# Performance work log

Measured on AMD Instinct MI355X. Metric: run time of the kernel, lower is better.

## Reference

```python
import math
import jax
import jax.numpy as jnp
from jax import lax

D_MODEL = 2048
BATCH = 2
SEQ = 4096
DEPTH = 4

GRID_W = 64
CTX_LEN = 256
N_MIXERS = 3
N_LAYERS_A = (DEPTH + 2) // N_MIXERS
N_LAYERS_B = (DEPTH + 1) // N_MIXERS
N_LAYERS_C = DEPTH // N_MIXERS
N_MOD = 9
D_FF = 5632
RMS_EPS = 1e-6
NEG_INF = -1e30
CHUNK = 128
A_WIDTH = D_MODEL
A_GROUPS = 16
A_GROUP_DIM = A_WIDTH // A_GROUPS
N_HEADS = 16
HEAD_DIM = D_MODEL // N_HEADS
WIN_H = 8
WIN_W = 16
C_WIDTH = D_MODEL
C_GROUP = 16
C_GROUPS = C_WIDTH // C_GROUP
C_STATE = 64
DT_MIN = 1e-3
DT_MAX = 1e-1


def _rms_norm(x, gain):
    xf = x.astype(jnp.float32)
    xf = xf * lax.rsqrt(jnp.mean(xf * xf, axis=-1, keepdims=True) + RMS_EPS)
    return (xf * gain.astype(jnp.float32)).astype(x.dtype)


def _adaln(cond, w, b):
    m = jax.nn.silu(cond) @ w + b
    return m.reshape(cond.shape[0], N_MOD, D_MODEL)


def _sublayer_in(h, gain, mod, s):
    shift = mod[:, 3 * s, None, :]
    scale = mod[:, 3 * s + 1, None, :]
    return _rms_norm(h, gain) * (1.0 + scale) + shift


def _sublayer_gate(mod, s):
    return mod[:, 3 * s + 2, None, :]


def _swiglu(x, w_gu, w_down):
    g, u = jnp.split(x @ w_gu, 2, axis=-1)
    return (jax.nn.silu(g) * u) @ w_down


def _chunk_gmlp(x, w_in, v_gain, w_s, b_s, w_out):
    bsz, length, _ = x.shape
    u, v = jnp.split(jax.nn.gelu(x @ w_in), 2, axis=-1)
    v = _rms_norm(v, v_gain).reshape(bsz, length // CHUNK, CHUNK, A_GROUPS, A_GROUP_DIM)
    s = jnp.einsum("gpq,bnqgc->bnpgc", w_s, v) + b_s.T[None, None, :, :, None]
    return (u * s.reshape(bsz, length, A_WIDTH)) @ w_out


def _nat_project(h, w_qkv, q_gain, k_gain):
    bsz, length, _ = h.shape
    qkv = (h @ w_qkv).reshape(bsz, length, 3, N_HEADS, HEAD_DIM)
    return _rms_norm(qkv[:, :, 0], q_gain), _rms_norm(qkv[:, :, 1], k_gain), qkv[:, :, 2]


def _neighbourhood_attention(h, hc, w_qkv, q_gain, k_gain, rpb, w_out, ctx_out):
    bsz, length, _ = h.shape
    rows = length // GRID_W
    kh = min(WIN_H, rows)
    scale = HEAD_DIM ** -0.5
    q, k, v = _nat_project(h, w_qkv, q_gain, k_gain)
    qc, kc, vc = _nat_project(hc, w_qkv, q_gain, k_gain)
    grid = (bsz, rows, GRID_W, N_HEADS, HEAD_DIM)
    q, k, v = q.reshape(grid), k.reshape(grid), v.reshape(grid)
    qcol = jnp.arange(GRID_W)[:, None]
    kcol = jnp.arange(GRID_W)[None, :]
    cstart = jnp.clip(qcol - WIN_W // 2, 0, GRID_W - WIN_W)
    col_valid = (kcol >= cstart) & (kcol < cstart + WIN_W)
    dc_idx = jnp.clip(kcol - qcol, 1 - WIN_W, WIN_W - 1) + (WIN_W - 1)
    n_win = kh * GRID_W

    def row_block(r):
        rstart = jnp.clip(r - kh // 2, 0, rows - kh)
        q_r = lax.dynamic_index_in_dim(q, r, axis=1, keepdims=False)
        k_r = lax.dynamic_slice_in_dim(k, rstart, kh, axis=1)
        v_r = lax.dynamic_slice_in_dim(v, rstart, kh, axis=1)
        dr_idx = rstart + jnp.arange(kh) - r + (WIN_H - 1)
        bias = rpb[:, dr_idx[None, :, None], dc_idx[:, None, :]]
        s_win = jnp.einsum("bqhd,bjkhd->bhqjk", q_r, k_r, preferred_element_type=jnp.float32) * scale
        s_win = jnp.where(col_valid[:, None, :], s_win + bias, NEG_INF)
        s_ctx = jnp.einsum("bqhd,bchd->bhqc", q_r, kc, preferred_element_type=jnp.float32) * scale
        p = jax.nn.softmax(jnp.concatenate([s_win.reshape(bsz, N_HEADS, GRID_W, n_win), s_ctx], axis=-1), axis=-1)
        p_win = p[..., :n_win].reshape(bsz, N_HEADS, GRID_W, kh, GRID_W).astype(v.dtype)
        p_ctx = p[..., n_win:].astype(vc.dtype)
        return jnp.einsum("bhqjk,bjkhd->bqhd", p_win, v_r) + jnp.einsum("bhqc,bchd->bqhd", p_ctx, vc)

    o = lax.map(row_block, jnp.arange(rows))
    y = jnp.moveaxis(o, 0, 1).reshape(bsz, length, D_MODEL) @ w_out
    y_ctx = None
    if ctx_out:
        s = jnp.einsum("bqhd,bkhd->bhqk", qc, kc, preferred_element_type=jnp.float32) * scale
        p = jax.nn.softmax(s, axis=-1).astype(vc.dtype)
        y_ctx = jnp.einsum("bhqk,bkhd->bqhd", p, vc).reshape(bsz, hc.shape[1], D_MODEL) @ w_out
    return y, y_ctx


def _ssm_combine(e1, e2):
    a1, b1 = e1
    a2, b2 = e2
    return a1 * a2, a2 * b1 + b2


def _s5_direction(u, uc, a_re, a_im, log_dt, b_re, b_im, c_re, c_im, reverse, ctx_out):
    f32 = jnp.float32
    lam = lax.complex(a_re.astype(f32), a_im.astype(f32))
    dt = jnp.exp(log_dt.astype(f32))[:, None]
    a_bar = jnp.exp(lam * dt)
    b_bar = ((a_bar - 1.0) / lam)[..., None] * lax.complex(b_re.astype(f32), b_im.astype(f32))
    b_bar_re, b_bar_im = jnp.real(b_bar), jnp.imag(b_bar)
    c_re32, c_im32 = c_re.astype(f32), c_im.astype(f32)

    def drive(w):
        wg = w.astype(f32).reshape(w.shape[0], w.shape[1], C_GROUPS, C_GROUP)
        return lax.complex(jnp.einsum("gpc,blgc->blgp", b_bar_re, wg),
                           jnp.einsum("gpc,blgc->blgp", b_bar_im, wg))

    def scan(bu):
        a = jnp.broadcast_to(a_bar, (1,) + bu.shape[1:])
        return lax.associative_scan(_ssm_combine, (a, bu), reverse=reverse, axis=1)[1]

    def readout(hs):
        y = (jnp.einsum("gcp,blgp->blgc", c_re32, jnp.real(hs))
             - jnp.einsum("gcp,blgp->blgc", c_im32, jnp.imag(hs)))
        return y.reshape(hs.shape[0], hs.shape[1], C_WIDTH)

    hs_ctx = scan(drive(uc))
    h0 = hs_ctx[:, 0] if reverse else hs_ctx[:, -1]
    start = -1 if reverse else 0
    bu = drive(u).at[:, start].add(a_bar * h0)
    y = readout(scan(bu))
    y_ctx = readout(hs_ctx) if ctx_out else None
    return y, y_ctx


def _glu(y, w_glu):
    a, g = jnp.split(jax.nn.gelu(y) @ w_glu, 2, axis=-1)
    return a * jax.nn.sigmoid(g)


def _s5_mixer(h, hc, w_in, a_re, a_im, log_dt, b_re, b_im, c_re, c_im, d_skip, w_glu, ctx_out):
    u = h @ w_in
    uc = hc @ w_in
    y = d_skip * u.astype(jnp.float32)
    y_ctx = d_skip * uc.astype(jnp.float32) if ctx_out else None
    for di, rev in enumerate((False, True)):
        yd, yd_ctx = _s5_direction(u, uc, a_re[di], a_im[di], log_dt[di], b_re[di], b_im[di],
                                   c_re[di], c_im[di], rev, ctx_out)
        y = y + yd
        if ctx_out:
            y_ctx = y_ctx + yd_ctx
    out_ctx = _glu(y_ctx, w_glu) if ctx_out else None
    return _glu(y, w_glu), out_ctx


def setup_inputs(seed: int = 0) -> dict:
    key = jax.random.key(seed)
    ks = iter(jax.random.split(key, 40))
    f32 = jnp.float32

    def nrm(shape, s):
        return jax.random.normal(next(ks), shape, f32) * s

    D = D_MODEL
    n_idx = jnp.arange(C_STATE, dtype=f32)
    return {
        "x": nrm((BATCH, SEQ, D), 1.0),
        "c": nrm((BATCH, D), 1.0),
        "ctx": nrm((BATCH, CTX_LEN, D), 1.0),
        "c_ctx": nrm((D,), 1.0),
        "w_ada": nrm((DEPTH, D, N_MOD * D), 0.5 * D ** -0.5),
        "b_ada": nrm((DEPTH, N_MOD * D), 0.02),
        "norm_g": 1.0 + nrm((DEPTH, 3, D), 0.02),
        "ffn_w_gu": nrm((DEPTH, 2, D, 2 * D_FF), D ** -0.5),
        "ffn_w_down": nrm((DEPTH, 2, D_FF, D), D_FF ** -0.5),
        "a_w_in": nrm((N_LAYERS_A, D, 2 * A_WIDTH), D ** -0.5),
        "a_v_gain": 1.0 + nrm((N_LAYERS_A, A_WIDTH), 0.02),
        "a_w_s": nrm((N_LAYERS_A, A_GROUPS, CHUNK, CHUNK), CHUNK ** -0.5),
        "a_b_s": nrm((N_LAYERS_A, A_GROUPS, CHUNK), 0.02),
        "a_w_out": nrm((N_LAYERS_A, A_WIDTH, D), A_WIDTH ** -0.5),
        "b_w_qkv": nrm((N_LAYERS_B, D, 3 * D), D ** -0.5),
        "b_q_gain": 1.0 + nrm((N_LAYERS_B, HEAD_DIM), 0.02),
        "b_k_gain": 1.0 + nrm((N_LAYERS_B, HEAD_DIM), 0.02),
        "b_rpb": nrm((N_LAYERS_B, N_HEADS, 2 * WIN_H - 1, 2 * WIN_W - 1), 0.02),
        "b_w_out": nrm((N_LAYERS_B, D, D), D ** -0.5),
        "c_w_in": nrm((N_LAYERS_C, D, C_WIDTH), D ** -0.5),
        "c_a_re": -0.5 + nrm((N_LAYERS_C, 2, C_GROUPS, C_STATE), 0.01),
        "c_a_im": math.pi * n_idx + nrm((N_LAYERS_C, 2, C_GROUPS, C_STATE), 0.01),
        "c_log_dt": jax.random.uniform(next(ks), (N_LAYERS_C, 2, C_GROUPS), f32,
                                       minval=math.log(DT_MIN), maxval=math.log(DT_MAX)),
        "c_b_re": nrm((N_LAYERS_C, 2, C_GROUPS, C_STATE, C_GROUP), (2 * C_GROUP) ** -0.5),
        "c_b_im": nrm((N_LAYERS_C, 2, C_GROUPS, C_STATE, C_GROUP), (2 * C_GROUP) ** -0.5),
        "c_c_re": nrm((N_LAYERS_C, 2, C_GROUPS, C_GROUP, C_STATE), (2 * C_STATE) ** -0.5),
        "c_c_im": nrm((N_LAYERS_C, 2, C_GROUPS, C_GROUP, C_STATE), (2 * C_STATE) ** -0.5),
        "c_d": nrm((N_LAYERS_C, C_WIDTH), 1.0),
        "c_w_glu": nrm((N_LAYERS_C, C_WIDTH, 2 * D), C_WIDTH ** -0.5),
    }


def reference(x, c, ctx, c_ctx, w_ada, b_ada, norm_g, ffn_w_gu, ffn_w_down,
              a_w_in, a_v_gain, a_w_s, a_b_s, a_w_out,
              b_w_qkv, b_q_gain, b_k_gain, b_rpb, b_w_out,
              c_w_in, c_a_re, c_a_im, c_log_dt, c_b_re, c_b_im, c_c_re, c_c_im, c_d, c_w_glu):
    h, hc = x, ctx
    for i in range(DEPTH):
        kind = i % N_MIXERS
        j = i // N_MIXERS
        last = i == DEPTH - 1
        ctx_in = (not last) or kind != 0
        ctx_out = not last
        mod = _adaln(c, w_ada[i], b_ada[i])
        mod_c = _adaln(c_ctx[None], w_ada[i], b_ada[i])

        h = h + 0.5 * _sublayer_gate(mod, 0) * _swiglu(_sublayer_in(h, norm_g[i, 0], mod, 0),
                                                       ffn_w_gu[i, 0], ffn_w_down[i, 0])
        if ctx_in:
            hc = hc + 0.5 * _sublayer_gate(mod_c, 0) * _swiglu(_sublayer_in(hc, norm_g[i, 0], mod_c, 0),
                                                               ffn_w_gu[i, 0], ffn_w_down[i, 0])
        xin = _sublayer_in(h, norm_g[i, 1], mod, 1)
        if kind == 0:
            y = _chunk_gmlp(xin, a_w_in[j], a_v_gain[j], a_w_s[j], a_b_s[j], a_w_out[j])
            y_c = None
            if ctx_out:
                xin_c = _sublayer_in(hc, norm_g[i, 1], mod_c, 1)
                y_c = _chunk_gmlp(xin_c, a_w_in[j], a_v_gain[j], a_w_s[j], a_b_s[j], a_w_out[j])
        elif kind == 1:
            xin_c = _sublayer_in(hc, norm_g[i, 1], mod_c, 1)
            y, y_c = _neighbourhood_attention(xin, xin_c, b_w_qkv[j], b_q_gain[j], b_k_gain[j],
                                              b_rpb[j], b_w_out[j], ctx_out)
        else:
            xin_c = _sublayer_in(hc, norm_g[i, 1], mod_c, 1)
            y, y_c = _s5_mixer(xin, xin_c, c_w_in[j], c_a_re[j], c_a_im[j], c_log_dt[j],
                               c_b_re[j], c_b_im[j], c_c_re[j], c_c_im[j], c_d[j], c_w_glu[j], ctx_out)
        h = h + _sublayer_gate(mod, 1) * y
        h = h + 0.5 * _sublayer_gate(mod, 2) * _swiglu(_sublayer_in(h, norm_g[i, 2], mod, 2),
                                                       ffn_w_gu[i, 1], ffn_w_down[i, 1])
        if ctx_out:
            hc = hc + _sublayer_gate(mod_c, 1) * y_c
            hc = hc + 0.5 * _sublayer_gate(mod_c, 2) * _swiglu(_sublayer_in(hc, norm_g[i, 2], mod_c, 2),
                                                               ffn_w_gu[i, 1], ffn_w_down[i, 1])
    return h
```

## Files before the change

### kernel.hip

```cpp
#include <hip/hip_runtime.h>
#include <cstdio>
#include <cstdint>
namespace pg8 {
#define PG8_LAS __attribute__((address_space(3)))
typedef unsigned short bf16_t;
typedef short bf16x8 __attribute__((ext_vector_type(8)));
typedef float f32x4 __attribute__((ext_vector_type(4)));
typedef unsigned u32x4 __attribute__((ext_vector_type(4)));
constexpr int BM = 256, BK = 64, HALF = 128, HTB = HALF * BK * 2  , STAGE_BYTES = 8 * HTB, NXCD = 8, WGM = 8;

__host__ __device__ __forceinline__ int lds_byte(int r, int c) { const int st = (r >> 4) * 2 + (c >> 5), rr = r & 15, cc = c & 31, ob = rr * 64 + cc * 2; return st * 1024 + (ob ^ (((ob >> 9) & 1) << 5)); }
__host__ __device__ __forceinline__ void stage_rc(int b, int& R, int& C) { const int st = b / 1024, sb = b % 1024, swz = sb ^ (((sb >> 9) & 1) << 5); R = (st >> 1) * 16 + swz / 64; C = (st & 1) * 32 + (swz % 64) / 2; }
__host__ __device__ __forceinline__ int perm32(int rho) { const int n = rho >> 4, i = rho & 15; return 8 * (i >> 2) + 4 * n + (i & 3); }

struct Unit { int pm, pn; };
struct Gemm { const bf16_t* A; const bf16_t* Bt; int M, N, K; };

struct StaticOrder {
    int nM, nN, nwg, G, c;
    __host__ __device__ void init(int M, int N, int G_, int c_) { nM = M / BM; nN = N / BM; nwg = nM * nN; G = G_; c = c_; }
    __host__ __device__ bool next(int i, Unit& u) const {
        const long L = (long)i * G + c; if (L >= nwg) return false;
        int wgid = (int)L; { const int q = nwg / NXCD, r = nwg % NXCD, xcd = wgid % NXCD, off = wgid / NXCD; wgid = (xcd < r ? xcd * (q + 1) : r * (q + 1) + (xcd - r) * q) + off; }
        const int nig = WGM * nN, gid = wgid / nig, fm = gid * WGM, gsz = (nM - fm) < WGM ? (nM - fm) : WGM;
        u.pm = fm + ((wgid % nig) % gsz); u.pn = (wgid % nig) / gsz; return true;
    }
    __device__ __forceinline__ void a_ready(const Unit&) const {}
    __device__ __forceinline__ void done(const Unit&) const {}
};
__device__ __forceinline__ unsigned cvt_pk_bf16(float lo, float hi) { unsigned r; asm volatile("v_cvt_pk_bf16_f32 %0, %1, %2" : "=v"(r) : "v"(lo), "v"(hi)); return r; }
__device__ __forceinline__ float fsigmoid(float x) { return __builtin_amdgcn_rcpf(1.0f + __builtin_amdgcn_exp2f(-1.44269504f * x)); }
__device__ __forceinline__ float fsilu(float x) { return x * fsigmoid(x); }
__device__ __forceinline__ float fgelu(float x) { return x * fsigmoid(1.5957691216f * (x + 0.044715f * x * x * x)); }
constexpr int ROWS_LAT = 8192, ROWS_ALL = 8704, MODW = 9 * 2048;

struct EpiSwiglu {
    static constexpr bool PERM = true, AFTER_DRAIN = false;
    bf16_t* O; int ldc;
    __device__ __forceinline__ void operator()(const f32x4 (&acc)[2][2][4][2], const Unit& u, int wr, int wc, int fr, int fq) const {
        const int row0 = u.pm * BM + wr * 64 + fr, col0 = u.pn * HALF + wc * 32 + 8 * fq;
#pragma unroll
        for (int ai = 0; ai < 2; ++ai)
#pragma unroll
            for (int m = 0; m < 4; ++m) { bf16_t* rowp = O + (size_t)(row0 + ai * HALF + m * 16) * ldc + col0;
                const f32x4 g0 = acc[ai][0][m][0], g1 = acc[ai][0][m][1], u0 = acc[ai][1][m][0], u1 = acc[ai][1][m][1];
                u32x4 w; w.x = cvt_pk_bf16(fsilu(g0[0]) * u0[0], fsilu(g0[1]) * u0[1]); w.y = cvt_pk_bf16(fsilu(g0[2]) * u0[2], fsilu(g0[3]) * u0[3]);
                w.z = cvt_pk_bf16(fsilu(g1[0]) * u1[0], fsilu(g1[1]) * u1[1]); w.w = cvt_pk_bf16(fsilu(g1[2]) * u1[2], fsilu(g1[3]) * u1[3]);
                *(u32x4*)rowp = w; }
    }
};
struct EpiRes {
    static constexpr bool PERM = false, AFTER_DRAIN = false;
    const float* blat; const float* bctx; float* olat; float* octx; const float* gate; float f;
    __device__ __forceinline__ void operator()(const f32x4 (&acc)[2][2][4][2], const Unit& u, int wr, int wc, int fr, int fq) const {
        const bool isctx = u.pm >= 32; const int cls = isctx ? 2 : (u.pm >> 4);
        const float* base = isctx ? bctx : blat; float* out = isctx ? octx : olat;
        const int row0 = (isctx ? u.pm - 32 : u.pm) * BM + wr * 64 + fr, col0 = u.pn * BM + wc * 32 + 4 * fq;
        const float* gp = gate + cls * MODW + col0;
        f32x4 gv[2][2];
#pragma unroll
        for (int bj = 0; bj < 2; ++bj)
#pragma unroll
            for (int n = 0; n < 2; ++n) gv[bj][n] = *(const f32x4*)(gp + bj * HALF + n * 16) * f;
#pragma unroll
        for (int ai = 0; ai < 2; ++ai)
#pragma unroll
            for (int m = 0; m < 4; ++m) { const size_t off = (size_t)(row0 + ai * HALF + m * 16) * 2048 + col0;
#pragma unroll
                for (int bj = 0; bj < 2; ++bj)
#pragma unroll
                    for (int n = 0; n < 2; ++n) { const f32x4 b = *(const f32x4*)(base + off + bj * HALF + n * 16); *(f32x4*)(out + off + bj * HALF + n * 16) = b + gv[bj][n] * acc[ai][bj][m][n]; } }
    }
};
struct EpiGluRes {
    static constexpr bool PERM = false, AFTER_DRAIN = false;
    const float* blat; const float* bctx; float* olat; float* octx; const float* gate;
    __device__ __forceinline__ void operator()(const f32x4 (&acc)[2][2][4][2], const Unit& u, int wr, int wc, int fr, int fq) const {
        const bool isctx = u.pm >= 32; const int cls = isctx ? 2 : (u.pm >> 4);
        const float* base = isctx ? bctx : blat; float* out = isctx ? octx : olat;
        const int row0 = (isctx ? u.pm - 32 : u.pm) * BM + wr * 64 + fr, col0 = u.pn * HALF + wc * 32 + 4 * fq;
        const float* gp = gate + cls * MODW + col0;
        f32x4 gv[2];
#pragma unroll
        for (int n = 0; n < 2; ++n) gv[n] = *(const f32x4*)(gp + n * 16);
#pragma unroll
        for (int ai = 0; ai < 2; ++ai)
// ... 20 lines not shown
#pragma unroll
                        for (int j = 0; j < 4; ++j) { v0[j] = fgelu(v0[j]); v1[j] = fgelu(v1[j]); } }
                    u32x4 w; w.x = cvt_pk_bf16(v0[0], v0[1]); w.y = cvt_pk_bf16(v0[2], v0[3]); w.z = cvt_pk_bf16(v1[0], v1[1]); w.w = cvt_pk_bf16(v1[2], v1[3]);
                    *(u32x4*)(rowp + bj * HALF) = w;
                    if (MODE != 0) { float s = (v0[0] * v0[0] + v0[1] * v0[1]) + (v0[2] * v0[2] + v0[3] * v0[3]) + (v1[0] * v1[0] + v1[1] * v1[1]) + (v1[2] * v1[2] + v1[3] * v1[3]);
                        if (MODE == 2) { if (u.pn < 16) { s += __shfl_xor(s, 16); s += __shfl_xor(s, 32); if (fq == 0) unsafeAtomicAdd(ss + (size_t)(2 * u.pn + bj) * ROWS_ALL + row, s); } }
                        else s1 += s; } }
                if (MODE == 1) { if (u.pn >= 8) { s1 += __shfl_xor(s1, 16); s1 += __shfl_xor(s1, 32); if (fq == 0) unsafeAtomicAdd(ss + row, s1); } } }
    }
};

template <class Epi, class Sched, bool ALIGN_EPI = false, bool SP2 = false>
__device__ __forceinline__ void gemm_phase(PG8_LAS unsigned char* lds, const Gemm g, const Sched& S, const Epi& E) {
    int tid_l = threadIdx.x; asm volatile("" : "+v"(tid_l));
    const int tid = tid_l, wid = __builtin_amdgcn_readfirstlane(tid >> 6), lane = tid & 63, wr = wid >> 2, wc = wid & 3, fr = lane & 15, fq = lane >> 4;
    const int K = g.K, nt = K / BK;
    unsigned voffA[2], voffB[2];
#pragma unroll
    for (int i = 0; i < 2; ++i) { int R, C; stage_rc(tid * 16 + i * 8192, R, C); const int Rb = Epi::PERM ? ((R & ~31) + perm32(R & 31)) : R;
        voffA[i] = (unsigned)(R * K + C) * 2u; voffB[i] = (unsigned)(Rb * K + C) * 2u; }
    const size_t kstep = (size_t)(BK * 2);
    const size_t hstep = (size_t)HALF * K * 2;
    const size_t tstep = 2 * hstep;
    const unsigned ldsw = (unsigned)wid * 1024u;
    const int aoff = lds_byte(wr * 64 + fr, fq * 8), boff = lds_byte(wc * 32 + fr, fq * 8);
#define PG8_SA(b, h) (((b) * 2 + (h)) * HTB)
#define PG8_SB(b, h) ((4 + (b) * 2 + (h)) * HTB)
#define PG8_STAGE(bufoff, gbase, voff) do { _Pragma("unroll") for (int _i = 0; _i < 2; ++_i) \
        __builtin_amdgcn_global_load_lds((const unsigned*)((const char*)(gbase) + (voff)[_i]), (PG8_LAS unsigned*)(lds + (bufoff) + ldsw + _i * 8192), 16, 0, 0); } while (0)
#define PG8_LDA(dst, b, h) do { _Pragma("unroll") for (int m = 0; m < 4; ++m) _Pragma("unroll") for (int k = 0; k < 2; ++k) dst[m][k] = *(const PG8_LAS bf16x8*)(lds + PG8_SA(b, h) + aoff + m * 2048 + k * 1024); } while (0)
#define PG8_LDB(dst, b, h) do { _Pragma("unroll") for (int n = 0; n < 2; ++n) _Pragma("unroll") for (int k = 0; k < 2; ++k) dst[n][k] = *(const PG8_LAS bf16x8*)(lds + PG8_SB(b, h) + boff + n * 2048 + k * 1024); } while (0)
// ... 3 lines not shown
#define PG8_WAIT_L(n) asm volatile("s_waitcnt lgkmcnt(" #n ")" ::: "memory")
#define PG8_BAR __builtin_amdgcn_s_barrier()
#define PG8_SCHED __builtin_amdgcn_sched_barrier(0)
    Unit cur, nxt; int ui = 0;
    if (!S.next(0, cur)) return;
    f32x4 acc[2][2][4][2];
#pragma unroll
    for (int a = 0; a < 2; ++a)
#pragma unroll
        for (int b = 0; b < 2; ++b)
#pragma unroll
            for (int m = 0; m < 4; ++m)
#pragma unroll
                for (int n = 0; n < 2; ++n) acc[a][b][m][n] = (f32x4){0.f, 0.f, 0.f, 0.f};
    bf16x8 At[4][2], B0[2][2], B1[2][2];
    const char* cA = (const char*)g.A + (size_t)cur.pm * tstep; const char* cB = (const char*)g.Bt + (size_t)cur.pn * tstep;
    S.a_ready(cur);
    if constexpr (SP2) {
        PG8_STAGE(PG8_SB(0, 0), cB, voffB); PG8_STAGE(PG8_SB(0, 1), cB + hstep, voffB); PG8_STAGE(PG8_SA(0, 0), cA, voffA); PG8_STAGE(PG8_SA(0, 1), cA + hstep, voffA);
        if (wr == 1) PG8_BAR;
        PG8_WAIT_V(2); PG8_BAR;
        PG8_STAGE(PG8_SB(1, 0), cB + kstep, voffB); PG8_STAGE(PG8_SA(1, 0), cA + kstep, voffA); PG8_STAGE(PG8_SB(1, 1), cB + hstep + kstep, voffB);
        PG8_WAIT_V(6); PG8_BAR;
    } else {
        PG8_STAGE(PG8_SB(0, 0), cB, voffB); PG8_STAGE(PG8_SA(0, 0), cA, voffA); PG8_STAGE(PG8_SB(0, 1), cB + hstep, voffB); PG8_STAGE(PG8_SA(0, 1), cA + hstep, voffA);
        if (wr == 1) PG8_BAR;
        PG8_WAIT_V(4); PG8_BAR;
        PG8_STAGE(PG8_SB(1, 0), cB + kstep, voffB); PG8_STAGE(PG8_SA(1, 0), cA + kstep, voffA); PG8_STAGE(PG8_SB(1, 1), cB + hstep + kstep, voffB);
        PG8_WAIT_V(6); PG8_BAR;
    }
    for (;;) {
        const bool has_next = S.next(ui + 1, nxt);
        const char* nA = has_next ? (const char*)g.A + (size_t)nxt.pm * tstep : cA; const char* nB = has_next ? (const char*)g.Bt + (size_t)nxt.pn * tstep : cB;
        for (int t = 0; t < nt; t += 2) {
            const bool last = (t == nt - 2);
            const char* a1 = cA + (size_t)(t + 1) * kstep;
            const char* a2 = last ? nA : cA + (size_t)(t + 2) * kstep; const char* b2 = last ? nB : cB + (size_t)(t + 2) * kstep;
            const char* a3 = a2 + kstep; const char* b3 = b2 + kstep;
            if (last && has_next) S.a_ready(nxt);
            if constexpr (SP2) {
            PG8_LDB(B0, 0, 0); PG8_LDB(B1, 0, 1); PG8_SCHED; PG8_LDA(At, 0, 0); PG8_STAGE(PG8_SA(1, 1), a1 + hstep, voffA);
            PG8_WAIT_V(8); PG8_WAIT_L(0); PG8_BAR; PG8_MMA(0, 0, At, B0); PG8_MMA(0, 1, At, B1); PG8_BAR; PG8_SCHED;
            PG8_LDA(At, 0, 1); PG8_STAGE(PG8_SB(0, 0), b2, voffB); PG8_STAGE(PG8_SB(0, 1), b2 + hstep, voffB); PG8_STAGE(PG8_SA(0, 0), a2, voffA);
            PG8_WAIT_V(8); PG8_WAIT_L(0); PG8_BAR; PG8_MMA(1, 0, At, B0); PG8_MMA(1, 1, At, B1); PG8_BAR; PG8_SCHED;
            PG8_LDB(B0, 1, 0); PG8_LDB(B1, 1, 1); PG8_SCHED; PG8_LDA(At, 1, 0); PG8_STAGE(PG8_SA(0, 1), a2 + hstep, voffA);
            PG8_WAIT_V(8); PG8_WAIT_L(0); PG8_BAR; PG8_MMA(0, 0, At, B0); PG8_MMA(0, 1, At, B1); PG8_BAR; PG8_SCHED;
            PG8_LDA(At, 1, 1); PG8_STAGE(PG8_SB(1, 0), b3, voffB); PG8_STAGE(PG8_SB(1, 1), b3 + hstep, voffB); PG8_STAGE(PG8_SA(1, 0), a3, voffA);
            PG8_WAIT_V(8); PG8_WAIT_L(0); PG8_BAR; PG8_MMA(1, 0, At, B0); PG8_MMA(1, 1, At, B1); PG8_BAR; PG8_SCHED;
// ... 122 lines not shown
typedef short b8 __attribute__((ext_vector_type(8)));
typedef unsigned v4u __attribute__((ext_vector_type(4)));
typedef unsigned v2u __attribute__((ext_vector_type(2)));
#define LDS_WAIT() asm volatile("s_waitcnt lgkmcnt(0)" ::: "memory")
#define MFMA32(a, b, c) __builtin_amdgcn_mfma_f32_32x32x16_bf16((a), (b), (c), 0, 0, 0)
#define MFMA16(a, b, c) __builtin_amdgcn_mfma_f32_16x16x32_bf16((a), (b), (c), 0, 0, 0)

using pg8::MODW;
constexpr int NWAVES = 8, NTHR = 512;
constexpr int D = 2048, DFF = 5632, ML = 8192, MC = 512, MT = 8704;
constexpr float RMS_EPS = 1e-6f;
#ifndef MK_ONE_LAUNCH
#define MK_ONE_LAUNCH 1
#endif
constexpr int NPHASES = 42;
#ifndef NO_ATTN
#define NO_ATTN 0
#endif
#ifndef NO_SCAN
#define NO_SCAN 0
#endif
#ifndef NO_SPAT
#define NO_SPAT 0
#endif
#ifndef NO_P0
#define NO_P0 0
#endif

constexpr size_t MiB = 1u << 20;
constexpr size_t WS_CTL = 0;
constexpr size_t WS_VSS = 1 * MiB;
constexpr size_t WS_QKSS = 1 * MiB + 128 * 1024;
constexpr size_t WS_MOD = 3 * MiB;
constexpr size_t ZERO_BYTES = 4 * MiB;
constexpr size_t WS_HC = 4 * MiB;
constexpr size_t WS_XN = 8 * MiB;
constexpr size_t WS_ACT = 42 * MiB;
constexpr size_t WS_Y = 144 * MiB;
constexpr size_t WS_WGU = 280 * MiB, WS_WDN = 632 * MiB, WS_AWIN = 808 * MiB, WS_AWOUT = 840 * MiB, WS_AWS = 856 * MiB;
constexpr size_t WS_BQKV = 857 * MiB, WS_BWO = 881 * MiB, WS_CWIN = 889 * MiB, WS_CGLU = 897 * MiB, WS_END = 913 * MiB;
constexpr int CW_BAR = 4096, BAR_STRIDE = 3584;
static_assert((CW_BAR + 48 * BAR_STRIDE) * 4 <= (int)MiB, "ctl");
constexpr int LDS_BYTES = 147456;
constexpr int MISC_OFF = 131072 + 320;

__device__ __forceinline__ float bf2f(unsigned short b) { return __uint_as_float(((unsigned)b) << 16); }
__device__ __forceinline__ unsigned pk_bf16(float lo, float hi) { return pg8::cvt_pk_bf16(lo, hi); }
__device__ __forceinline__ unsigned pk_bf16_m(float lo, float hi) { unsigned r; asm volatile("v_cvt_pk_bf16_f32 %0, %1, %2\n\ts_nop 1" : "=v"(r) : "v"(lo), "v"(hi)); return r; }
__device__ __forceinline__ float wave_sum(float v) {
#pragma unroll
    for (int o = 1; o < 64; o <<= 1) v += __shfl_xor(v, o);
    return v;
}

#define OPAQUE_V(x) asm volatile("" : "+v"(x))
// ... 8 lines not shown
    LDS_WAIT(); asm volatile("" ::: "memory");
    const int c = lane & 7;
#pragma unroll
    for (int j = 0; j < 4; ++j) { const int n = (lane >> 3) + 8 * j; const LAS float* s = scr + (8 * c) * 33 + n;
        v4u o; o.x = pk_bf16(s[0 * 33], s[1 * 33]); o.y = pk_bf16(s[2 * 33], s[3 * 33]); o.z = pk_bf16(s[4 * 33], s[5 * 33]); o.w = pk_bf16(s[6 * 33], s[7 * 33]);
        *(v4u*)(WT + (size_t)(drow0 + n) * K + k0 + 8 * c) = o; }
    LDS_WAIT(); asm volatile("" ::: "memory");
}
__device__ __forceinline__ void p0_prologue(const Args& a, LAS unsigned char* lds, int gw, int NGW, int tid, int lane, int wave) {
    OPAQUE_V(tid); OPAQUE_V(lane);
    LAS float* sl = (LAS float*)(lds + 73728);
    for (int i = tid; i < 3 * 2048; i += NTHR) { const float v = i < 4096 ? a.in[1][i] : a.in[3][i - 4096]; sl[i] = v / (1.0f + __expf(-v)); }
    __syncthreads();
    LAS float* scr = (LAS float*)(lds + wave * 8704);
    unsigned char* ws = a.ws;
    constexpr int I_ADA = 4 * 72 * 16, I_GU = 32 * 352, I_DN = 88 * 64, I_AIN = 32 * 128, I_SQ = 32 * 64, I_QKV = 32 * 192, I_WS = 256;
    constexpr int NITEMS = I_ADA + 8 * I_GU + 8 * I_DN + 2 * I_AIN + 2 * I_SQ + I_QKV + I_SQ + I_SQ + I_AIN + I_WS;
    for (int it = gw; it < NITEMS; it += NGW) {
        int r = it;
        if (r < I_ADA) {
            const int layer = r / 1152, rr = r - layer * 1152, cb = rr >> 4, ks = rr & 15, n0 = cb * 256 + lane * 4, k0 = ks * 128;
            const float* Wp = a.in[4] + (size_t)layer * 2048 * MODW + (size_t)k0 * MODW + n0;
            v4f a0 = {0.f, 0.f, 0.f, 0.f}, a1 = a0, a2 = a0;
#pragma unroll 8
            for (int k = 0; k < 128; ++k) { const v4f w = *(const v4f*)(Wp + (size_t)k * MODW); a0 += w * sl[k0 + k]; a1 += w * sl[2048 + k0 + k]; a2 += w * sl[4096 + k0 + k]; }
            if (ks == 0) { const v4f bv = *(const v4f*)(a.in[5] + (size_t)layer * MODW + n0); a0 += bv; a1 += bv; a2 += bv; }
            float* mp = (float*)(ws + WS_MOD) + (size_t)layer * 3 * MODW + n0;
#pragma unroll
            for (int j = 0; j < 4; ++j) { unsafeAtomicAdd(mp + j, a0[j]); unsafeAtomicAdd(mp + MODW + j, a1[j]); unsafeAtomicAdd(mp + 2 * MODW + j, a2[j]); }
            continue; }
        r -= I_ADA;
        if (r < 8 * I_GU) { const int f = r / I_GU; tr_item(a.in[7] + (size_t)f * 2048 * 11264, 2048, 11264, (bf16*)(ws + WS_WGU) + (size_t)f * 11264 * 2048, 5632, r - f * I_GU, scr, lane); continue; } r -= 8 * I_GU;
        if (r < 8 * I_DN) { const int f = r / I_DN; tr_item(a.in[8] + (size_t)f * 5632 * 2048, 5632, 2048, (bf16*)(ws + WS_WDN) + (size_t)f * 2048 * 5632, 0, r - f * I_DN, scr, lane); continue; } r -= 8 * I_DN;
        if (r < 2 * I_AIN) { const int j = r / I_AIN; tr_item(a.in[9] + (size_t)j * 2048 * 4096, 2048, 4096, (bf16*)(ws + WS_AWIN) + (size_t)j * 4096 * 2048, 0, r - j * I_AIN, scr, lane); continue; } r -= 2 * I_AIN;
        if (r < 2 * I_SQ) { const int j = r / I_SQ; tr_item(a.in[13] + (size_t)j * 2048 * 2048, 2048, 2048, (bf16*)(ws + WS_AWOUT) + (size_t)j * 2048 * 2048, 0, r - j * I_SQ, scr, lane); continue; } r -= 2 * I_SQ;
        if (r < I_QKV) { tr_item(a.in[14], 2048, 6144, (bf16*)(ws + WS_BQKV), 0, r, scr, lane); continue; } r -= I_QKV;
        if (r < I_SQ) { tr_item(a.in[18], 2048, 2048, (bf16*)(ws + WS_BWO), 0, r, scr, lane); continue; } r -= I_SQ;
        if (r < I_SQ) { tr_item(a.in[19], 2048, 2048, (bf16*)(ws + WS_CWIN), 0, r, scr, lane); continue; } r -= I_SQ;
        if (r < I_AIN) { tr_item(a.in[28], 2048, 4096, (bf16*)(ws + WS_CGLU), 2048, r, scr, lane); continue; } r -= I_AIN;
        { const float* s = a.in[11] + (size_t)r * 2048 + lane * 4; bf16* d = (bf16*)(ws + WS_AWS) + (size_t)r * 2048 + lane * 4;
#pragma unroll
          for (int j = 0; j < 8; ++j) { const v4f v = *(const v4f*)(s + 256 * j); v2u o; o.x = pk_bf16(v[0], v[1]); o.y = pk_bf16(v[2], v[3]); *(v2u*)(d + 256 * j) = o; } }
    }
}

__device__ __forceinline__ void norm_phase(const float* hlat, const float* hctx, const float* gain, const float* modl, int s, bf16* xn, int M, int gw, int NGW, int lane) {
    OPAQUE_V(lane);
    for (int row = gw; row < M; row += NGW) {
        const bool isctx = row >= ML; const int cls = isctx ? 2 : (row >> 12);
        const v4f* xr = (const v4f*)(isctx ? hctx + (size_t)(row - ML) * D : hlat + (size_t)row * D) + lane;
        const v4f* sh = (const v4f*)(modl + cls * MODW + (3 * s) * D) + lane; const v4f* sc = sh + D / 4; const v4f* gn = (const v4f*)gain + lane;
        v4f v[8]; float ss = 0.f;
#pragma unroll
        for (int j = 0; j < 8; ++j) { v[j] = xr[64 * j]; ss += (v[j][0] * v[j][0] + v[j][1] * v[j][1]) + (v[j][2] * v[j][2] + v[j][3] * v[j][3]); }
        const float r = rsqrtf(wave_sum(ss) * (1.0f / D) + RMS_EPS);
        v2u* o = (v2u*)(xn + (size_t)row * D) + lane;
#pragma unroll
        for (int j = 0; j < 8; ++j) { const v4f y = v[j] * r * gn[64 * j] * (sc[64 * j] + 1.0f) + sh[64 * j]; v2u w; w.x = pk_bf16(y[0], y[1]); w.y = pk_bf16(y[2], y[3]); o[64 * j] = w; }
    }
}

__device__ __forceinline__ void spatial_phase(const bf16* uv, const float* vss, const bf16* wsb, const float* vgain, const float* bsg, bf16* su, int nchunk,
                                              LAS unsigned char* lds, int vcu, int G, int tid, int lane, int wave) {
    OPAQUE_V(tid); OPAQUE_V(lane);
    LAS float* rq = (LAS float*)lds;
    const int h = lane >> 5, r32 = lane & 31, cb = wave & 3, pb0 = (wave >> 2) * 2;
    for (int unit = vcu; unit < nchunk * 16; unit += G) {
        const int ch = unit >> 4, g = unit & 15, row0 = ch * 128;
        __syncthreads();
// ... 170 lines not shown
    LAS unsigned char* lds = (LAS unsigned char*)lds_raw;
    volatile LAS unsigned* MISC = (volatile LAS unsigned*)(lds + MISC_OFF);
    const int tid = threadIdx.x, lane = tid & 63, wave = __builtin_amdgcn_readfirstlane(tid >> 6);
    const int G = gridDim.x, bx = blockIdx.x, vcu = (G % 8 == 0) ? (bx % 8) * (G / 8) + bx / 8 : bx;
    const int gw = vcu * NWAVES + wave, NGW = G * NWAVES;
    for (int u = tid; u < (LDS_BYTES - 131072) / 4; u += NTHR) ((LAS unsigned*)(lds + 131072))[u] = 0u;
    __syncthreads();
    unsigned char* ws = a.ws;
    XcdBarrier bar = xcd_barrier_post((unsigned*)(ws + WS_CTL) + CW_BAR + a.li * BAR_STRIDE, MISC + 8);
    const int lo = a.ph_lo, hi = a.ph_hi;
    int pc = 0;
#define PH_IN (lo <= pc && pc < hi)
#define PH_END() do { if (pc + 1 < hi) xcd_barrier(bar); } while (0)
    float* mod = (float*)(ws + WS_MOD); float* hc = (float*)(ws + WS_HC);
    bf16* xn = (bf16*)(ws + WS_XN); bf16* act = (bf16*)(ws + WS_ACT); float* ybuf = (float*)(ws + WS_Y);
    float* vss = (float*)(ws + WS_VSS); float* qkss = (float*)(ws + WS_QKSS);

    if (PH_IN) { if (!NO_P0) p0_prologue(a, lds, gw, NGW, tid, lane, wave); PH_END(); } ++pc;

    for (int f = 0; f < 8; ++f) {
        const int layer = f >> 1, sub = f & 1, kind = layer % 3, M = (layer == 3) ? ML : MT;
        const float* modl = mod + (size_t)layer * 3 * MODW;
        const float* hin_l = (f == 0) ? a.in[0] : (const float*)a.out; const float* hin_c = (f == 0) ? a.in[2] : (const float*)hc;
        if (PH_IN) { norm_phase(hin_l, hin_c, a.in[6] + (size_t)(layer * 3 + 2 * sub) * D, modl, 2 * sub, xn, M, gw, NGW, lane); PH_END(); } ++pc;
        if (PH_IN) { pg8::Gemm g{xn, (const bf16*)(ws + WS_WGU) + (size_t)f * 11264 * 2048, M, 11264, 2048}; pg8::StaticOrder S; S.init(M, 11264, G, bx);
            pg8::EpiSwiglu E{act, DFF}; pg8::gemm_phase<pg8::EpiSwiglu, pg8::StaticOrder, true, true>(lds, g, S, E); PH_END(); } ++pc;
        if (PH_IN) { pg8::Gemm g{act, (const bf16*)(ws + WS_WDN) + (size_t)f * 2048 * 5632, M, 2048, DFF}; pg8::StaticOrder S; S.init(M, 2048, G, bx);
            pg8::EpiRes E{hin_l, hin_c, a.out, hc, modl + (6 * sub + 2) * D, 0.5f}; pg8::gemm_phase<pg8::EpiRes, pg8::StaticOrder, true, true>(lds, g, S, E); PH_END(); } ++pc;
        if (sub == 0) {
            const int j = layer / 3;
            if (PH_IN) { norm_phase(a.out, hc, a.in[6] + (size_t)(layer * 3 + 1) * D, modl, 1, xn, M, gw, NGW, lane); PH_END(); } ++pc;
            if (kind == 0) {
                if (PH_IN) { pg8::Gemm g{xn, (const bf16*)(ws + WS_AWIN) + (size_t)j * 4096 * 2048, M, 4096, 2048}; pg8::StaticOrder S; S.init(M, 4096, G, bx);
                    pg8::EpiBf<1> E{act, 4096, vss + (size_t)j * MT}; pg8::gemm_phase<pg8::EpiBf<1>, pg8::StaticOrder, true, true>(lds, g, S, E); PH_END(); } ++pc;
                if (PH_IN) { if (!NO_SPAT) spatial_phase(act, vss + (size_t)j * MT, (const bf16*)(ws + WS_AWS) + (size_t)j * 16 * 128 * 128, a.in[10] + (size_t)j * D, a.in[12] + (size_t)j * 16 * 128, xn, M / 128, lds, vcu, G, tid, lane, wave); PH_END(); } ++pc;
            } else if (kind == 1) {
                if (PH_IN) { pg8::Gemm g{xn, (const bf16*)(ws + WS_BQKV), M, 6144, 2048}; pg8::StaticOrder S; S.init(M, 6144, G, bx);
                    pg8::EpiBf<2> E{act, 6144, qkss}; pg8::gemm_phase<pg8::EpiBf<2>, pg8::StaticOrder, true, true>(lds, g, S, E); PH_END(); } ++pc;
                if (PH_IN) { if (!NO_ATTN) attn_phase(act, qkss, a.in[15], a.in[16], a.in[17], xn, gw, NGW, lane); PH_END(); } ++pc;
            } else {
                if (PH_IN) { pg8::Gemm g{xn, (const bf16*)(ws + WS_CWIN), M, 2048, 2048}; pg8::StaticOrder S; S.init(M, 2048, G, bx);
                    pg8::EpiBf<0> E{act, 2048, nullptr}; pg8::gemm_phase<pg8::EpiBf<0>, pg8::StaticOrder, true, true>(lds, g, S, E); PH_END(); } ++pc;
                if (PH_IN) { if (!NO_SCAN) scan_phase(act, a.in[20], a.in[21], a.in[22], a.in[23], a.in[24], a.in[25], a.in[26], ybuf, lds, bx, G, wave, lane); PH_END(); } ++pc;
                if (PH_IN) { s5post_phase(act, ybuf, a.in[27], xn, M, gw, NGW, lane); PH_END(); } ++pc;
            }
            if (kind != 2) {
                if (PH_IN) { const bf16* wo = kind == 0 ? (const bf16*)(ws + WS_AWOUT) + (size_t)j * 2048 * 2048 : (const bf16*)(ws + WS_BWO);
                    pg8::Gemm g{xn, wo, M, 2048, 2048}; pg8::StaticOrder S; S.init(M, 2048, G, bx);
                    pg8::EpiRes E{a.out, hc, a.out, hc, modl + 5 * D, 1.0f}; pg8::gemm_phase<pg8::EpiRes, pg8::StaticOrder, true, true>(lds, g, S, E); PH_END(); } ++pc;
            } else {
                if (PH_IN) { pg8::Gemm g{xn, (const bf16*)(ws + WS_CGLU), M, 4096, 2048}; pg8::StaticOrder S; S.init(M, 4096, G, bx);
                    pg8::EpiGluRes E{a.out, hc, a.out, hc, modl + 5 * D}; pg8::gemm_phase<pg8::EpiGluRes, pg8::StaticOrder, true, true>(lds, g, S, E); PH_END(); } ++pc;
            }
        }
    }
#undef PH_IN
#undef PH_END
}

extern "C" void kernel_launch(void* const* d_in, const int* in_sizes, int n_in, void* d_out, int out_size, void* d_ws, size_t ws_size, hipStream_t stream) {
    static int grid = 0;
    if (grid == 0) {
        if (n_in != 29 || out_size != ML * D || ws_size < WS_END) { fprintf(stderr, "kernel_launch: unexpected shapes (n_in %d out %d ws %zu)\n", n_in, out_size, ws_size); grid = -1; return; }
        int dev = 0, cus = 0, per_cu = 0;
        if (hipGetDevice(&dev) != hipSuccess || hipDeviceGetAttribute(&cus, hipDeviceAttributeMultiprocessorCount, dev) != hipSuccess) { grid = -1; return; }
        if (hipFuncSetAttribute((const void*)fwd_kernel, hipFuncAttributeMaxDynamicSharedMemorySize, LDS_BYTES) != hipSuccess) { fprintf(stderr, "kernel_launch: hipFuncSetAttribute failed\n"); grid = -1; return; }
// ... 20 lines not shown
```

Baseline: 6.965 ms.

## Split-K the context rows of residual GEMMs and reduce partials in next norm

The residual-producing GEMMs (FFN down-projection and mixer output projection) now schedule the 512 context rows as K-split pieces (16 slices) instead of full-K tiles, writing gated partial products to a workspace slab. The following norm phase sums the slab partials into the context residual stream before normalising. The context stream is also copied into workspace in the prologue so it can be updated in place. The intent is to balance work across CUs so the context tail tiles no longer serialize at the end of each GEMM phase, at the cost of extra slab traffic and a larger workspace.

```diff
diff --git a/kernel.hip b/kernel.hip
--- a/kernel.hip
+++ b/kernel.hip
@@ -13,17 +13,30 @@
 __host__ __device__ __forceinline__ void stage_rc(int b, int& R, int& C) { const int st = b / 1024, sb = b % 1024, swz = sb ^ (((sb >> 9) & 1) << 5); R = (st >> 1) * 16 + swz / 64; C = (st & 1) * 32 + (swz % 64) / 2; }
 __host__ __device__ __forceinline__ int perm32(int rho) { const int n = rho >> 4, i = rho & 15; return 8 * (i >> 2) + 4 * n + (i & 3); }
 
-struct Unit { int pm, pn; };
+struct Unit { int pm, pn, kt0, nkt, part; };
 struct Gemm { const bf16_t* A; const bf16_t* Bt; int M, N, K; };
 
 struct StaticOrder {
-    int nM, nN, nwg, G, c;
-    __host__ __device__ void init(int M, int N, int G_, int c_) { nM = M / BM; nN = N / BM; nwg = nM * nN; G = G_; c = c_; }
+    int nM, nN, nwg, G, c, nkt;
+    __host__ __device__ void init(int M, int N, int K, int G_, int c_) { nM = M / BM; nN = N / BM; nwg = nM * nN; G = G_; c = c_; nkt = K / BK; }
     __host__ __device__ bool next(int i, Unit& u) const {
         const long L = (long)i * G + c; if (L >= nwg) return false;
         int wgid = (int)L; { const int q = nwg / NXCD, r = nwg % NXCD, xcd = wgid % NXCD, off = wgid / NXCD; wgid = (xcd < r ? xcd * (q + 1) : r * (q + 1) + (xcd - r) * q) + off; }
         const int nig = WGM * nN, gid = wgid / nig, fm = gid * WGM, gsz = (nM - fm) < WGM ? (nM - fm) : WGM;
-        u.pm = fm + ((wgid % nig) % gsz); u.pn = (wgid % nig) / gsz; return true;
+        u.pm = fm + ((wgid % nig) % gsz); u.pn = (wgid % nig) / gsz; u.kt0 = 0; u.nkt = nkt; u.part = 0; return true;
+    }
+    __device__ __forceinline__ void a_ready(const Unit&) const {}
+    __device__ __forceinline__ void done(const Unit&) const {}
+};
+struct SplitOrder {
+    StaticOrder lat; int nlat, npiece, nN, nkt, split, G, c;
+    __device__ void init(int N, int K, int G_, int c_, int split_, bool has_ctx) { lat.init(8192, N, K, G_, c_); nN = N / BM; nkt = K / BK; split = split_; nlat = 32 * nN; npiece = has_ctx ? 2 * nN * split_ : 0; G = G_; c = c_; }
+    __device__ bool next(int i, Unit& u) const {
+        const long L = (long)i * G + c;
+        if (L < nlat) return lat.next(i, u);
+        const int q = (int)(L - nlat); if (q >= npiece) return false;
+        const int cu = q / split, s = q - cu * split, PP = nkt >> 1, p0 = s * PP / split, p1 = (s + 1) * PP / split;
+        u.pm = 32 + cu / nN; u.pn = cu % nN; u.kt0 = 2 * p0; u.nkt = 2 * (p1 - p0); u.part = 1 + s; return true;
     }
     __device__ __forceinline__ void a_ready(const Unit&) const {}
     __device__ __forceinline__ void done(const Unit&) const {}
@@ -51,7 +64,7 @@
 };
 struct EpiRes {
     static constexpr bool PERM = false, AFTER_DRAIN = false;
-    const float* blat; const float* bctx; float* olat; float* octx; const float* gate; float f;
+    const float* blat; const float* bctx; float* olat; float* octx; const float* gate; float* slab; float f;
     __device__ __forceinline__ void operator()(const f32x4 (&acc)[2][2][4][2], const Unit& u, int wr, int wc, int fr, int fq) const {
         const bool isctx = u.pm >= 32; const int cls = isctx ? 2 : (u.pm >> 4);
         const float* base = isctx ? bctx : blat; float* out = isctx ? octx : olat;
@@ -69,7 +82,9 @@
 #pragma unroll
                 for (int bj = 0; bj < 2; ++bj)
 #pragma unroll
-                    for (int n = 0; n < 2; ++n) { const f32x4 b = *(const f32x4*)(base + off + bj * HALF + n * 16); *(f32x4*)(out + off + bj * HALF + n * 16) = b + gv[bj][n] * acc[ai][bj][m][n]; } }
+                    for (int n = 0; n < 2; ++n) {
+                        if (u.part) *(f32x4*)(slab + (size_t)(u.part - 1) * (512 * 2048) + off + bj * HALF + n * 16) = gv[bj][n] * acc[ai][bj][m][n];
+                        else { const f32x4 b = *(const f32x4*)(base + off + bj * HALF + n * 16); *(f32x4*)(out + off + bj * HALF + n * 16) = b + gv[bj][n] * acc[ai][bj][m][n]; } } }
     }
 };
 struct EpiGluRes {
@@ -120,7 +135,7 @@
 __device__ __forceinline__ void gemm_phase(PG8_LAS unsigned char* lds, const Gemm g, const Sched& S, const Epi& E) {
     int tid_l = threadIdx.x; asm volatile("" : "+v"(tid_l));
     const int tid = tid_l, wid = __builtin_amdgcn_readfirstlane(tid >> 6), lane = tid & 63, wr = wid >> 2, wc = wid & 3, fr = lane & 15, fq = lane >> 4;
-    const int K = g.K, nt = K / BK;
+    const int K = g.K;
     unsigned voffA[2], voffB[2];
 #pragma unroll
     for (int i = 0; i < 2; ++i) { int R, C; stage_rc(tid * 16 + i * 8192, R, C); const int Rb = Epi::PERM ? ((R & ~31) + perm32(R & 31)) : R;
@@ -154,7 +169,7 @@
 #pragma unroll
                 for (int n = 0; n < 2; ++n) acc[a][b][m][n] = (f32x4){0.f, 0.f, 0.f, 0.f};
     bf16x8 At[4][2], B0[2][2], B1[2][2];
-    const char* cA = (const char*)g.A + (size_t)cur.pm * tstep; const char* cB = (const char*)g.Bt + (size_t)cur.pn * tstep;
+    const char* cA = (const char*)g.A + (size_t)cur.pm * tstep + (size_t)cur.kt0 * kstep; const char* cB = (const char*)g.Bt + (size_t)cur.pn * tstep + (size_t)cur.kt0 * kstep;
     S.a_ready(cur);
     if constexpr (SP2) {
         PG8_STAGE(PG8_SB(0, 0), cB, voffB); PG8_STAGE(PG8_SB(0, 1), cB + hstep, voffB); PG8_STAGE(PG8_SA(0, 0), cA, voffA); PG8_STAGE(PG8_SA(0, 1), cA + hstep, voffA);
@@ -171,7 +186,8 @@
     }
     for (;;) {
         const bool has_next = S.next(ui + 1, nxt);
-        const char* nA = has_next ? (const char*)g.A + (size_t)nxt.pm * tstep : cA; const char* nB = has_next ? (const char*)g.Bt + (size_t)nxt.pn * tstep : cB;
+        const char* nA = has_next ? (const char*)g.A + (size_t)nxt.pm * tstep + (size_t)nxt.kt0 * kstep : cA; const char* nB = has_next ? (const char*)g.Bt + (size_t)nxt.pn * tstep + (size_t)nxt.kt0 * kstep : cB;
+        const int nt = cur.nkt;
         for (int t = 0; t < nt; t += 2) {
             const bool last = (t == nt - 2);
             const char* a1 = cA + (size_t)(t + 1) * kstep;
@@ -324,6 +340,9 @@
 #define MK_ONE_LAUNCH 1
 #endif
 constexpr int NPHASES = 42;
+#ifndef KSPLIT
+#define KSPLIT 16
+#endif
 #ifndef NO_ATTN
 #define NO_ATTN 0
 #endif
@@ -347,8 +366,9 @@
 constexpr size_t WS_XN = 8 * MiB;
 constexpr size_t WS_ACT = 42 * MiB;
 constexpr size_t WS_Y = 144 * MiB;
+constexpr size_t WS_SLAB = 913 * MiB;
 constexpr size_t WS_WGU = 280 * MiB, WS_WDN = 632 * MiB, WS_AWIN = 808 * MiB, WS_AWOUT = 840 * MiB, WS_AWS = 856 * MiB;
-constexpr size_t WS_BQKV = 857 * MiB, WS_BWO = 881 * MiB, WS_CWIN = 889 * MiB, WS_CGLU = 897 * MiB, WS_END = 913 * MiB;
+constexpr size_t WS_BQKV = 857 * MiB, WS_BWO = 881 * MiB, WS_CWIN = 889 * MiB, WS_CGLU = 897 * MiB, WS_END = 977 * MiB;
 constexpr int CW_BAR = 4096, BAR_STRIDE = 3584;
 static_assert((CW_BAR + 48 * BAR_STRIDE) * 4 <= (int)MiB, "ctl");
 constexpr int LDS_BYTES = 147456;
@@ -387,8 +407,8 @@
     __syncthreads();
     LAS float* scr = (LAS float*)(lds + wave * 8704);
     unsigned char* ws = a.ws;
-    constexpr int I_ADA = 4 * 72 * 16, I_GU = 32 * 352, I_DN = 88 * 64, I_AIN = 32 * 128, I_SQ = 32 * 64, I_QKV = 32 * 192, I_WS = 256;
-    constexpr int NITEMS = I_ADA + 8 * I_GU + 8 * I_DN + 2 * I_AIN + 2 * I_SQ + I_QKV + I_SQ + I_SQ + I_AIN + I_WS;
+    constexpr int I_ADA = 4 * 72 * 16, I_GU = 32 * 352, I_DN = 88 * 64, I_AIN = 32 * 128, I_SQ = 32 * 64, I_QKV = 32 * 192, I_WS = 256, I_HC = 256;
+    constexpr int NITEMS = I_ADA + 8 * I_GU + 8 * I_DN + 2 * I_AIN + 2 * I_SQ + I_QKV + I_SQ + I_SQ + I_AIN + I_WS + I_HC;
     for (int it = gw; it < NITEMS; it += NGW) {
         int r = it;
         if (r < I_ADA) {
@@ -411,13 +431,17 @@
         if (r < I_SQ) { tr_item(a.in[18], 2048, 2048, (bf16*)(ws + WS_BWO), 0, r, scr, lane); continue; } r -= I_SQ;
         if (r < I_SQ) { tr_item(a.in[19], 2048, 2048, (bf16*)(ws + WS_CWIN), 0, r, scr, lane); continue; } r -= I_SQ;
         if (r < I_AIN) { tr_item(a.in[28], 2048, 4096, (bf16*)(ws + WS_CGLU), 2048, r, scr, lane); continue; } r -= I_AIN;
+        if (r >= I_WS) { r -= I_WS; const v4f* s = (const v4f*)(a.in[2] + (size_t)r * 4096) + lane; v4f* d = (v4f*)((float*)(ws + WS_HC) + (size_t)r * 4096) + lane;
+#pragma unroll
+          for (int j = 0; j < 16; ++j) d[64 * j] = s[64 * j];
+          continue; }
         { const float* s = a.in[11] + (size_t)r * 2048 + lane * 4; bf16* d = (bf16*)(ws + WS_AWS) + (size_t)r * 2048 + lane * 4;
 #pragma unroll
           for (int j = 0; j < 8; ++j) { const v4f v = *(const v4f*)(s + 256 * j); v2u o; o.x = pk_bf16(v[0], v[1]); o.y = pk_bf16(v[2], v[3]); *(v2u*)(d + 256 * j) = o; } }
     }
 }
 
-__device__ __forceinline__ void norm_phase(const float* hlat, const float* hctx, const float* gain, const float* modl, int s, bf16* xn, int M, int gw, int NGW, int lane) {
+__device__ __forceinline__ void norm_phase(const float* hlat, float* hctx, const float* slab, const float* gain, const float* modl, int s, bf16* xn, int M, int gw, int NGW, int lane) {
     OPAQUE_V(lane);
     for (int row = gw; row < M; row += NGW) {
         const bool isctx = row >= ML; const int cls = isctx ? 2 : (row >> 12);
@@ -425,7 +449,17 @@
         const v4f* sh = (const v4f*)(modl + cls * MODW + (3 * s) * D) + lane; const v4f* sc = sh + D / 4; const v4f* gn = (const v4f*)gain + lane;
         v4f v[8]; float ss = 0.f;
 #pragma unroll
-        for (int j = 0; j < 8; ++j) { v[j] = xr[64 * j]; ss += (v[j][0] * v[j][0] + v[j][1] * v[j][1]) + (v[j][2] * v[j][2] + v[j][3] * v[j][3]); }
+        for (int j = 0; j < 8; ++j) v[j] = xr[64 * j];
+        if (isctx && slab) {
+            for (int sl = 0; sl < KSPLIT; ++sl) { const v4f* pr = (const v4f*)(slab + ((size_t)sl * 512 + (row - ML)) * D) + lane;
+#pragma unroll
+                for (int j = 0; j < 8; ++j) v[j] += pr[64 * j]; }
+            v4f* xw = (v4f*)(hctx + (size_t)(row - ML) * D) + lane;
+#pragma unroll
+            for (int j = 0; j < 8; ++j) xw[64 * j] = v[j];
+        }
+#pragma unroll
+        for (int j = 0; j < 8; ++j) ss += (v[j][0] * v[j][0] + v[j][1] * v[j][1]) + (v[j][2] * v[j][2] + v[j][3] * v[j][3]);
         const float r = rsqrtf(wave_sum(ss) * (1.0f / D) + RMS_EPS);
         v2u* o = (v2u*)(xn + (size_t)row * D) + lane;
 #pragma unroll
@@ -626,42 +660,43 @@
 #define PH_END() do { if (pc + 1 < hi) xcd_barrier(bar); } while (0)
     float* mod = (float*)(ws + WS_MOD); float* hc = (float*)(ws + WS_HC);
     bf16* xn = (bf16*)(ws + WS_XN); bf16* act = (bf16*)(ws + WS_ACT); float* ybuf = (float*)(ws + WS_Y);
-    float* vss = (float*)(ws + WS_VSS); float* qkss = (float*)(ws + WS_QKSS);
+    float* vss = (float*)(ws + WS_VSS); float* qkss = (float*)(ws + WS_QKSS); float* slab = (float*)(ws + WS_SLAB);
+    bool pend = false;
 
     if (PH_IN) { if (!NO_P0) p0_prologue(a, lds, gw, NGW, tid, lane, wave); PH_END(); } ++pc;
 
     for (int f = 0; f < 8; ++f) {
         const int layer = f >> 1, sub = f & 1, kind = layer % 3, M = (layer == 3) ? ML : MT;
         const float* modl = mod + (size_t)layer * 3 * MODW;
-        const float* hin_l = (f == 0) ? a.in[0] : (const float*)a.out; const float* hin_c = (f == 0) ? a.in[2] : (const float*)hc;
-        if (PH_IN) { norm_phase(hin_l, hin_c, a.in[6] + (size_t)(layer * 3 + 2 * sub) * D, modl, 2 * sub, xn, M, gw, NGW, lane); PH_END(); } ++pc;
-        if (PH_IN) { pg8::Gemm g{xn, (const bf16*)(ws + WS_WGU) + (size_t)f * 11264 * 2048, M, 11264, 2048}; pg8::StaticOrder S; S.init(M, 11264, G, bx);
+        const float* hin_l = (f == 0) ? a.in[0] : (const float*)a.out;
+        if (PH_IN) { norm_phase(hin_l, hc, pend ? slab : nullptr, a.in[6] + (size_t)(layer * 3 + 2 * sub) * D, modl, 2 * sub, xn, M, gw, NGW, lane); PH_END(); } ++pc; pend = false;
+        if (PH_IN) { pg8::Gemm g{xn, (const bf16*)(ws + WS_WGU) + (size_t)f * 11264 * 2048, M, 11264, 2048}; pg8::StaticOrder S; S.init(M, 11264, 2048, G, bx);
             pg8::EpiSwiglu E{act, DFF}; pg8::gemm_phase<pg8::EpiSwiglu, pg8::StaticOrder, true, true>(lds, g, S, E); PH_END(); } ++pc;
-        if (PH_IN) { pg8::Gemm g{act, (const bf16*)(ws + WS_WDN) + (size_t)f * 2048 * 5632, M, 2048, DFF}; pg8::StaticOrder S; S.init(M, 2048, G, bx);
-            pg8::EpiRes E{hin_l, hin_c, a.out, hc, modl + (6 * sub + 2) * D, 0.5f}; pg8::gemm_phase<pg8::EpiRes, pg8::StaticOrder, true, true>(lds, g, S, E); PH_END(); } ++pc;
+        if (PH_IN) { pg8::Gemm g{act, (const bf16*)(ws + WS_WDN) + (size_t)f * 2048 * 5632, M, 2048, DFF}; pg8::SplitOrder S; S.init(2048, DFF, G, bx, KSPLIT, M > ML);
+            pg8::EpiRes E{hin_l, hc, a.out, hc, modl + (6 * sub + 2) * D, slab, 0.5f}; pg8::gemm_phase<pg8::EpiRes, pg8::SplitOrder, true, true>(lds, g, S, E); PH_END(); } ++pc; pend = M > ML;
         if (sub == 0) {
             const int j = layer / 3;
-            if (PH_IN) { norm_phase(a.out, hc, a.in[6] + (size_t)(layer * 3 + 1) * D, modl, 1, xn, M, gw, NGW, lane); PH_END(); } ++pc;
+            if (PH_IN) { norm_phase(a.out, hc, pend ? slab : nullptr, a.in[6] + (size_t)(layer * 3 + 1) * D, modl, 1, xn, M, gw, NGW, lane); PH_END(); } ++pc; pend = false;
             if (kind == 0) {
-                if (PH_IN) { pg8::Gemm g{xn, (const bf16*)(ws + WS_AWIN) + (size_t)j * 4096 * 2048, M, 4096, 2048}; pg8::StaticOrder S; S.init(M, 4096, G, bx);
+                if (PH_IN) { pg8::Gemm g{xn, (const bf16*)(ws + WS_AWIN) + (size_t)j * 4096 * 2048, M, 4096, 2048}; pg8::StaticOrder S; S.init(M, 4096, 2048, G, bx);
                     pg8::EpiBf<1> E{act, 4096, vss + (size_t)j * MT}; pg8::gemm_phase<pg8::EpiBf<1>, pg8::StaticOrder, true, true>(lds, g, S, E); PH_END(); } ++pc;
                 if (PH_IN) { if (!NO_SPAT) spatial_phase(act, vss + (size_t)j * MT, (const bf16*)(ws + WS_AWS) + (size_t)j * 16 * 128 * 128, a.in[10] + (size_t)j * D, a.in[12] + (size_t)j * 16 * 128, xn, M / 128, lds, vcu, G, tid, lane, wave); PH_END(); } ++pc;
             } else if (kind == 1) {
-                if (PH_IN) { pg8::Gemm g{xn, (const bf16*)(ws + WS_BQKV), M, 6144, 2048}; pg8::StaticOrder S; S.init(M, 6144, G, bx);
+                if (PH_IN) { pg8::Gemm g{xn, (const bf16*)(ws + WS_BQKV), M, 6144, 2048}; pg8::StaticOrder S; S.init(M, 6144, 2048, G, bx);
                     pg8::EpiBf<2> E{act, 6144, qkss}; pg8::gemm_phase<pg8::EpiBf<2>, pg8::StaticOrder, true, true>(lds, g, S, E); PH_END(); } ++pc;
                 if (PH_IN) { if (!NO_ATTN) attn_phase(act, qkss, a.in[15], a.in[16], a.in[17], xn, gw, NGW, lane); PH_END(); } ++pc;
             } else {
-                if (PH_IN) { pg8::Gemm g{xn, (const bf16*)(ws + WS_CWIN), M, 2048, 2048}; pg8::StaticOrder S; S.init(M, 2048, G, bx);
+                if (PH_IN) { pg8::Gemm g{xn, (const bf16*)(ws + WS_CWIN), M, 2048, 2048}; pg8::StaticOrder S; S.init(M, 2048, 2048, G, bx);
                     pg8::EpiBf<0> E{act, 2048, nullptr}; pg8::gemm_phase<pg8::EpiBf<0>, pg8::StaticOrder, true, true>(lds, g, S, E); PH_END(); } ++pc;
                 if (PH_IN) { if (!NO_SCAN) scan_phase(act, a.in[20], a.in[21], a.in[22], a.in[23], a.in[24], a.in[25], a.in[26], ybuf, lds, bx, G, wave, lane); PH_END(); } ++pc;
                 if (PH_IN) { s5post_phase(act, ybuf, a.in[27], xn, M, gw, NGW, lane); PH_END(); } ++pc;
             }
             if (kind != 2) {
                 if (PH_IN) { const bf16* wo = kind == 0 ? (const bf16*)(ws + WS_AWOUT) + (size_t)j * 2048 * 2048 : (const bf16*)(ws + WS_BWO);
-                    pg8::Gemm g{xn, wo, M, 2048, 2048}; pg8::StaticOrder S; S.init(M, 2048, G, bx);
-                    pg8::EpiRes E{a.out, hc, a.out, hc, modl + 5 * D, 1.0f}; pg8::gemm_phase<pg8::EpiRes, pg8::StaticOrder, true, true>(lds, g, S, E); PH_END(); } ++pc;
+                    pg8::Gemm g{xn, wo, M, 2048, 2048}; pg8::SplitOrder S; S.init(2048, 2048, G, bx, KSPLIT, M > ML);
+                    pg8::EpiRes E{a.out, hc, a.out, hc, modl + 5 * D, slab, 1.0f}; pg8::gemm_phase<pg8::EpiRes, pg8::SplitOrder, true, true>(lds, g, S, E); PH_END(); } ++pc; pend = M > ML;
             } else {
-                if (PH_IN) { pg8::Gemm g{xn, (const bf16*)(ws + WS_CGLU), M, 4096, 2048}; pg8::StaticOrder S; S.init(M, 4096, G, bx);
+                if (PH_IN) { pg8::Gemm g{xn, (const bf16*)(ws + WS_CGLU), M, 4096, 2048}; pg8::StaticOrder S; S.init(M, 4096, 2048, G, bx);
                     pg8::EpiGluRes E{a.out, hc, a.out, hc, modl + 5 * D}; pg8::gemm_phase<pg8::EpiGluRes, pg8::StaticOrder, true, true>(lds, g, S, E); PH_END(); } ++pc;
             }
         }
```

New measurement: 6.844 ms. About the same (-1.7%).
